# Performance work log

Measured on AMD Instinct MI355X. Metric: run time of the kernel, lower is better.

The kernel has to match this reference:

```python
import jax, jax.numpy as jnp
from jax import lax
import numpy as np

D_MODEL = 4096
BATCH = 8
SEQ = 2048
DEPTH = 1
DEC_BATCH = 32
DEC_SEQ = 16
PAST_LEN = 1024

CHUNK = 64
D_BRANCH = D_MODEL // 2
GMLP_CHUNK = 128
GMLP_GROUPS = 8
GMLP_GDIM = D_BRANCH // GMLP_GROUPS
N_HEADS = 16
HEAD_DIM = D_BRANCH // N_HEADS
PAST_CHUNKS = 8
BAND = (PAST_CHUNKS + 1) * CHUNK
WINDOW = PAST_CHUNKS * CHUNK
REL_CLIP = 128
PLE_DIM = 256
EPS = 1e-6
NEG_INF = -1e30


def _rmsnorm(x, g):
    xf = x.astype(jnp.float32)
    y = xf * lax.rsqrt(jnp.mean(xf * xf, axis=-1, keepdims=True) + EPS)
    return (y * g.astype(jnp.float32)).astype(x.dtype)


def _layernorm(x, g, b):
    xf = x.astype(jnp.float32)
    xc = xf - jnp.mean(xf, axis=-1, keepdims=True)
    y = xc * lax.rsqrt(jnp.mean(xc * xc, axis=-1, keepdims=True) + EPS)
    return (y * g.astype(jnp.float32) + b.astype(jnp.float32)).astype(x.dtype)


def _chunk_causal_mask(n):
    c = jnp.arange(n) // CHUNK
    return c[None, :] <= c[:, None]


def _rel_bias(rel_bias, d):
    idx = jnp.clip(d, -REL_CLIP, REL_CLIP) + REL_CLIP
    return jnp.take(rel_bias.astype(jnp.float32), idx, axis=1)


def _project_in(x, pre_g, w_in):
    h = _rmsnorm(x, pre_g)
    sizes = [D_BRANCH] * 7 + [D_MODEL] * 2
    offs = [int(o) for o in np.cumsum(sizes)[:-1]]
    return jnp.split(h @ w_in, offs, axis=-1)


def _gmlp_uv(u, v, ln_g, ln_b):
    u = jax.nn.gelu(u, approximate=False)
    vn = _layernorm(jax.nn.gelu(v, approximate=False), ln_g, ln_b)
    return u, vn


def _sgu_prompt(vn, w_s, b_s):
    B, S, _ = vn.shape
    n = S // GMLP_CHUNK
    w = jnp.where(_chunk_causal_mask(GMLP_CHUNK)[None], w_s, 0)
    vg = vn.reshape(B, n, GMLP_CHUNK, GMLP_GROUPS, GMLP_GDIM)
    out = jnp.einsum('gij,bnjgc->bnigc', w, vg) + b_s.T[None, None, :, :, None]
    return out.reshape(B, S, D_BRANCH)


def _sgu_sample(vn, w_s, b_s):
    B, T, _ = vn.shape
    w = jnp.where(_chunk_causal_mask(T)[None], w_s[:, :T, :T], 0)
    vg = vn.reshape(B, T, GMLP_GROUPS, GMLP_GDIM)
    out = jnp.einsum('gij,bjgc->bigc', w, vg) + b_s[:, :T].T[None, :, :, None]
    return out.reshape(B, T, D_BRANCH)


def _band_attention_prompt(q, k, v, rel_bias):
    B, S, H, Dh = q.shape
    n_c = S // CHUNK
    qc = (q * (Dh ** -0.5)).reshape(B, n_c, CHUNK, H, Dh)
    pad = ((0, 0), (WINDOW, 0), (0, 0), (0, 0))
    kc = jnp.pad(k, pad).reshape(B, n_c + PAST_CHUNKS, CHUNK, H, Dh)
    vc = jnp.pad(v, pad).reshape(B, n_c + PAST_CHUNKS, CHUNK, H, Dh)
    scores = jnp.concatenate(
        [jnp.einsum('bcqhd,bckhd->bhcqk', qc, kc[:, s:s + n_c]) for s in range(PAST_CHUNKS + 1)],
        axis=-1).astype(jnp.float32)
    q_off = jnp.arange(CHUNK)
    k_off = jnp.arange(BAND) - WINDOW
    bias = _rel_bias(rel_bias, q_off[:, None] - k_off[None, :])
    valid = (jnp.arange(n_c)[:, None] + (jnp.arange(BAND) // CHUNK)[None, :] - PAST_CHUNKS) >= 0
    scores = jnp.where(valid[None, None, :, None, :], scores + bias[None, :, None], NEG_INF)
    probs = jax.nn.softmax(scores, axis=-1).astype(v.dtype)
    out = jnp.einsum('bhcqk,bckhd->bcqhd', probs[..., :CHUNK], vc[:, 0:n_c])
    for s in range(1, PAST_CHUNKS + 1):
        out = out + jnp.einsum('bhcqk,bckhd->bcqhd',
                               probs[..., s * CHUNK:(s + 1) * CHUNK], vc[:, s:s + n_c])
    return out.reshape(B, S, H, Dh)


def _band_attention_sample(q, k_new, v_new, k_cache, v_cache, rel_bias):
    Dh = q.shape[-1]
    T = q.shape[1]
    Lc = k_cache.shape[1]
    keys = jnp.concatenate([k_cache, k_new], axis=1)
    vals = jnp.concatenate([v_cache, v_new], axis=1)
    scores = jnp.einsum('bqhd,bkhd->bhqk', q * (Dh ** -0.5), keys).astype(jnp.float32)
    k_off = jnp.concatenate([jnp.arange(Lc) - Lc, jnp.arange(T)])
    bias = _rel_bias(rel_bias, jnp.arange(T)[:, None] - k_off[None, :])
    probs = jax.nn.softmax(scores + bias[None], axis=-1).astype(vals.dtype)
    return jnp.einsum('bhqk,bkhd->bqhd', probs, vals)


def _merge_and_residual(x, y_a, y_b, g_a, g_b, w_up_a, w_up_b, w_out, post_g):
    m = jax.nn.sigmoid(g_a) * (y_a @ w_up_a) + jax.nn.sigmoid(g_b) * (y_b @ w_up_b)
    return x + _rmsnorm(m @ w_out, post_g)


def _ple(x, p, w_pg, w_pp):
    return x + jax.nn.sigmoid(x @ w_pg) * (p @ w_pp)


def _prompt_layer(x, p, pre_g, post_g, w_in, ln_g, ln_b, w_s, b_s, rel_bias,
                  w_up_a, w_up_b, w_out, w_pg, w_pp):
    B, S, _ = x.shape
    u, v, z_a, q, k, val, z_b, g_a, g_b = _project_in(x, pre_g, w_in)
    u, vn = _gmlp_uv(u, v, ln_g, ln_b)
    y_a = u * _sgu_prompt(vn, w_s, b_s) * jax.nn.silu(z_a)
    qh = q.reshape(B, S, N_HEADS, HEAD_DIM)
    kh = k.reshape(B, S, N_HEADS, HEAD_DIM)
    vh = val.reshape(B, S, N_HEADS, HEAD_DIM)
    y_b = _band_attention_prompt(qh, kh, vh, rel_bias).reshape(B, S, D_BRANCH) * jax.nn.silu(z_b)
    x = _merge_and_residual(x, y_a, y_b, g_a, g_b, w_up_a, w_up_b, w_out, post_g)
    x = _ple(x, p, w_pg, w_pp)
    keep = min(WINDOW, S)
    return x, kh[:, S - keep:], vh[:, S - keep:], vn[:, S - GMLP_CHUNK:]


def _sample_layer(x, p, k_cache, v_cache, pre_g, post_g, w_in, ln_g, ln_b, w_s, b_s, rel_bias,
                  w_up_a, w_up_b, w_out, w_pg, w_pp):
    B, T, _ = x.shape
    u, v, z_a, q, k, val, z_b, g_a, g_b = _project_in(x, pre_g, w_in)
    u, vn = _gmlp_uv(u, v, ln_g, ln_b)
    y_a = u * _sgu_sample(vn, w_s, b_s) * jax.nn.silu(z_a)
    qh = q.reshape(B, T, N_HEADS, HEAD_DIM)
    kh = k.reshape(B, T, N_HEADS, HEAD_DIM)
    vh = val.reshape(B, T, N_HEADS, HEAD_DIM)
    y_b = _band_attention_sample(qh, kh, vh, k_cache, v_cache, rel_bias).reshape(B, T, D_BRANCH)
    y_b = y_b * jax.nn.silu(z_b)
    x = _merge_and_residual(x, y_a, y_b, g_a, g_b, w_up_a, w_up_b, w_out, post_g)
    x = _ple(x, p, w_pg, w_pp)
    return x, kh, vh, vn


def setup_inputs(seed: int = 0) -> dict:
    key = jax.random.key(seed)
    ks = jax.random.split(key, 20)

    def nrm(k, shape, scale):
        return jax.random.normal(k, shape, jnp.float32) * scale

    cache_len = min(WINDOW, PAST_LEN)
    d_in = 7 * D_BRANCH + 2 * D_MODEL
    return {
        'x_prompt': nrm(ks[0], (BATCH, SEQ, D_MODEL), 1.0),
        'x_sample': nrm(ks[1], (DEC_BATCH, DEC_SEQ, D_MODEL), 1.0),
        'cache_attn_k': nrm(ks[2], (DEPTH, DEC_BATCH, cache_len, N_HEADS, HEAD_DIM), 1.0),
        'cache_attn_v': nrm(ks[3], (DEPTH, DEC_BATCH, cache_len, N_HEADS, HEAD_DIM), 1.0),
        'p_prompt': nrm(ks[4], (DEPTH, BATCH, SEQ, PLE_DIM), 1.0),
        'p_sample': nrm(ks[5], (DEPTH, DEC_BATCH, DEC_SEQ, PLE_DIM), 1.0),
        'norm_pre_g': 1.0 + nrm(ks[6], (DEPTH, D_MODEL), 0.01),
        'norm_post_g': 1.0 + nrm(ks[7], (DEPTH, D_MODEL), 0.01),
        'w_in': nrm(ks[8], (DEPTH, D_MODEL, d_in), D_MODEL ** -0.5),
        'gmlp_ln_g': 1.0 + nrm(ks[9], (DEPTH, D_BRANCH), 0.01),
        'gmlp_ln_b': nrm(ks[10], (DEPTH, D_BRANCH), 0.01),
        'gmlp_w_s': nrm(ks[11], (DEPTH, GMLP_GROUPS, GMLP_CHUNK, GMLP_CHUNK), 0.5 * GMLP_CHUNK ** -0.5),
        'gmlp_b_s': 1.0 + nrm(ks[12], (DEPTH, GMLP_GROUPS, GMLP_CHUNK), 0.01),
        'attn_rel_bias': nrm(ks[13], (DEPTH, N_HEADS, 2 * REL_CLIP + 1), 0.1),
        'w_up_a': nrm(ks[14], (DEPTH, D_BRANCH, D_MODEL), D_BRANCH ** -0.5),
        'w_up_b': nrm(ks[15], (DEPTH, D_BRANCH, D_MODEL), D_BRANCH ** -0.5),
        'w_out': nrm(ks[16], (DEPTH, D_MODEL, D_MODEL), D_MODEL ** -0.5),
        'w_ple_gate': nrm(ks[17], (DEPTH, D_MODEL, D_MODEL), D_MODEL ** -0.5),
        'w_ple_proj': nrm(ks[18], (DEPTH, PLE_DIM, D_MODEL), PLE_DIM ** -0.5),
    }


def reference(x_prompt, x_sample, cache_attn_k, cache_attn_v, p_prompt, p_sample,
              norm_pre_g, norm_post_g, w_in, gmlp_ln_g, gmlp_ln_b, gmlp_w_s, gmlp_b_s,
              attn_rel_bias, w_up_a, w_up_b, w_out, w_ple_gate, w_ple_proj):
    xp = x_prompt
    xs = x_sample
    kp_l, vp_l, ks_l, vs_l, gp_l, gs_l = [], [], [], [], [], []
    for i in range(DEPTH):
        xp, kp, vp, gp = _prompt_layer(
            xp, p_prompt[i], norm_pre_g[i], norm_post_g[i], w_in[i], gmlp_ln_g[i], gmlp_ln_b[i],
            gmlp_w_s[i], gmlp_b_s[i], attn_rel_bias[i], w_up_a[i], w_up_b[i], w_out[i],
            w_ple_gate[i], w_ple_proj[i])
        xs, kn, vn, gn = _sample_layer(
            xs, p_sample[i], cache_attn_k[i], cache_attn_v[i], norm_pre_g[i], norm_post_g[i],
            w_in[i], gmlp_ln_g[i], gmlp_ln_b[i], gmlp_w_s[i], gmlp_b_s[i], attn_rel_bias[i],
            w_up_a[i], w_up_b[i], w_out[i], w_ple_gate[i], w_ple_proj[i])
        kp_l.append(kp)
        vp_l.append(vp)
        ks_l.append(kn)
        vs_l.append(vn)
        gp_l.append(gp)
        gs_l.append(gn)
    new_k_prompt = jnp.stack(kp_l)
    new_v_prompt = jnp.stack(vp_l)
    new_k_sample = jnp.stack(ks_l)
    new_v_sample = jnp.stack(vs_l)
    gmlp_v_prompt = jnp.stack(gp_l)
    gmlp_v_sample = jnp.stack(gs_l)
    return (xp, xs, new_k_prompt, new_v_prompt, new_k_sample, new_v_sample, gmlp_v_prompt, gmlp_v_sample)
```

## Files before the change

### kernel.hip

```cpp
#include <hip/hip_runtime.h>
#include <cstdio>
#include <cstdint>

#ifndef MK_N_LAUNCHES
#define MK_N_LAUNCHES 1
#endif

constexpr int DM = 4096, DBR = 2048, NB = 8, SEQ = 2048, DECB = 32, DECT = 16;
constexpr int MP = NB * SEQ, MS = DECB * DECT, M = MP + MS;
constexpr int NIN = 7 * DBR + 2 * DM;
constexpr int NH = 16, HD = 128, PLE = 256, NGRP = 8, GCH = 128, GDIM = 256, CACHE = 512, NREL = 257;
constexpr float EPS = 1e-6f;
constexpr size_t OFF_Y = 0, OFF_KP = (size_t)M * DM, OFF_VP = OFF_KP + (size_t)NB * 512 * DBR, OFF_KS = OFF_VP + (size_t)NB * 512 * DBR,
                 OFF_VS = OFF_KS + (size_t)MS * DBR, OFF_GP = OFF_VS + (size_t)MS * DBR, OFF_GS = OFF_GP + (size_t)NB * GCH * DBR, OUT_TOTAL = OFF_GS + (size_t)MS * DBR;
constexpr size_t MiB = 1u << 20;
constexpr size_t WS_CTL = 0, CTL_ZERO_BYTES = 1 * MiB;
constexpr size_t WS_WIN = 1 * MiB, WS_WUA = 177 * MiB, WS_WUB = 193 * MiB, WS_WOUT = 209 * MiB, WS_WPG = 241 * MiB, WS_WPP = 273 * MiB, WS_WS = 275 * MiB, WS_PB = 276 * MiB;
constexpr size_t WS_H = 285 * MiB;
constexpr size_t WS_SEG = 417 * MiB;
constexpr size_t SEG2K = (size_t)M * DBR * 2;
constexpr size_t WS_P = 1143 * MiB, WS_SLAB = 1275 * MiB, WS_END = 1339 * MiB;
constexpr size_t WS_MBUF = WS_SEG, WS_T = WS_SEG + 2 * SEG2K, WS_X1B = WS_SEG + 4 * SEG2K;
static_assert(SEG2K == 66 * MiB && WS_SEG + 7 * SEG2K + 4 * SEG2K == WS_P && WS_H + 2 * SEG2K == WS_SEG, "ws map");
constexpr int CW_TMO = 0, CW_BAR = 4096;
// ... 28 lines not shown
    f32x2 e; e.x = __builtin_amdgcn_exp2f(s.x); e.y = __builtin_amdgcn_exp2f(s.y);
    const f32x2 m = v * (q * e), r = v - m;
    f32x2 o; o.x = v.x < 0.f ? m.x : r.x; o.y = v.y < 0.f ? m.y : r.y; return o;
}
__device__ __forceinline__ float wave_sum(float v) {
#pragma unroll
    for (int o = 1; o < 64; o <<= 1) v += __shfl_xor(v, o);
    return v;
}

namespace pg8 {
#define PG8_LAS __attribute__((address_space(3)))
typedef unsigned short bf16_t;
constexpr int BM = 256, BK = 64, HALF = 128, HTB = HALF * BK * 2, STAGE_BYTES = 8 * HTB, NXCD = 8, WGM = 8;
__host__ __device__ __forceinline__ int lds_byte(int r, int c) { const int st = (r >> 4) * 2 + (c >> 5), rr = r & 15, cc = c & 31, ob = rr * 64 + cc * 2; return st * 1024 + (ob ^ (((ob >> 9) & 1) << 5)); }
__host__ __device__ __forceinline__ void stage_rc(int b, int& R, int& C) { const int st = b / 1024, sb = b % 1024, swz = sb ^ (((sb >> 9) & 1) << 5); R = (st >> 1) * 16 + swz / 64; C = (st & 1) * 32 + (swz % 64) / 2; }
__host__ __device__ __forceinline__ int perm32(int rho) { const int n = rho >> 4, i = rho & 15; return 8 * (i >> 2) + 4 * n + (i & 3); }

struct Unit { int pm, pn, seg, kind, ks, nt; const char* a; const char* b; };
struct Order {
    const bf16_t *A, *Bt, *A2, *Bt2; int lda, ldb;
    int nMf, nN, nfull, G, c, nseg, ntf, nsub, nslice, nts, pm_sub0, nf_c, sub_first = 0;
    __device__ void init(const bf16_t* A_, const bf16_t* Bt_, const bf16_t* A2_, const bf16_t* Bt2_, int lda_, int ldb_, int Mfull, int N_, int Kseg, int nseg_, int G_, int c_, int Msub, int nslice_, int pm_sub0_) {
        A = A_; Bt = Bt_; A2 = A2_; Bt2 = Bt2_; lda = lda_; ldb = ldb_; nMf = Mfull / BM; nN = N_ / BM; nfull = nMf * nN; G = G_; c = c_; nseg = nseg_; ntf = Kseg / BK;
        nslice = nslice_; nsub = (Msub / BM) * nN * nslice_; nts = nslice_ ? (Kseg * nseg_ / nslice_) / BK : 0; pm_sub0 = pm_sub0_;
        nf_c = (c < nfull) ? (nfull - c + G - 1) / G : 0;
    }
    __device__ bool next(int i_, Unit& u) const {
        int i = i_; const size_t tA = (size_t)BM * lda * 2, tB = (size_t)BM * ldb * 2;
        const int ns_c = (c < nsub) ? (nsub - c + G - 1) / G : 0;
        if (sub_first) { if (i_ < ns_c) i = nf_c * nseg + i_; else { i = i_ - ns_c; if (i >= nf_c * nseg) return false; } }
        if (i < nf_c * nseg) {
            const int r = (nseg == 2) ? (i >> 1) : i; u.seg = (nseg == 2) ? (i & 1) : 0; u.kind = 0; u.ks = 0; u.nt = ntf;
            int wgid = r * G + c; { const int q = nfull / NXCD, rr = nfull % NXCD, xcd = wgid % NXCD, off = wgid / NXCD; wgid = (xcd < rr ? xcd * (q + 1) : rr * (q + 1) + (xcd - rr) * q) + off; }
            const int nig = WGM * nN, gid = wgid / nig, fm = gid * WGM, gsz = (nMf - fm) < WGM ? (nMf - fm) : WGM;
            u.pm = fm + ((wgid % nig) % gsz); u.pn = (wgid % nig) / gsz;
            u.a = (const char*)(u.seg ? A2 : A) + (size_t)u.pm * tA; u.b = (const char*)(u.seg ? Bt2 : Bt) + (size_t)u.pn * tB; return true;
        }
        const long sidx = (long)(nf_c + (i - nf_c * nseg)) * G + c - nfull;
        if (sidx >= nsub) return false;
        const int s = (int)sidx, ks = s % nslice, tile = s / nslice, sps = nslice / nseg;
        u.kind = 1; u.ks = ks; u.nt = nts; u.pn = tile % nN; u.pm = pm_sub0 + tile / nN; u.seg = ks / sps;
        const size_t kofs = (size_t)(ks % sps) * nts * BK * 2;
        u.a = (const char*)(u.seg ? A2 : A) + (size_t)u.pm * tA + kofs; u.b = (const char*)(u.seg ? Bt2 : Bt) + (size_t)u.pn * tB + kofs; return true;
    }
};

template <class Epi, bool ALIGN_EPI = true>
__device__ __forceinline__ void gemm_phase(PG8_LAS unsigned char* lds, const Order& S, const Epi& E) {
    const int tid = threadIdx.x, wid = __builtin_amdgcn_readfirstlane(tid >> 6), lane = tid & 63, wr = wid >> 2, wc = wid & 3, fr = lane & 15, fq = lane >> 4;
    unsigned voffA[2], voffB[2];
#pragma unroll
    for (int i = 0; i < 2; ++i) { int R, C; stage_rc(tid * 16 + i * 8192, R, C); const int Rb = Epi::PERM ? ((R & ~31) + perm32(R & 31)) : R;
        voffA[i] = (unsigned)(R * S.lda + C) * 2u; voffB[i] = (unsigned)(Rb * S.ldb + C) * 2u; }
    const size_t kstep = (size_t)(BK * 2);
    const size_t hstepA = (size_t)HALF * S.lda * 2, hstepB = (size_t)HALF * S.ldb * 2;
    const unsigned ldsw = (unsigned)wid * 1024u;
    const int aoff = lds_byte(wr * 64 + fr, fq * 8), boff = lds_byte(wc * 32 + fr, fq * 8);
#define PG8_SA(b, h) (((b) * 2 + (h)) * HTB)
#define PG8_SB(b, h) ((4 + (b) * 2 + (h)) * HTB)
#define PG8_STAGE(bufoff, gbase, voff) do { _Pragma("unroll") for (int _i = 0; _i < 2; ++_i) \
        __builtin_amdgcn_global_load_lds((const unsigned*)((const char*)(gbase) + (voff)[_i]), (PG8_LAS unsigned*)(lds + (bufoff) + ldsw + _i * 8192), 16, 0, 0); } while (0)
#define PG8_LDA(dst, b, h) do { _Pragma("unroll") for (int m = 0; m < 4; ++m) _Pragma("unroll") for (int k = 0; k < 2; ++k) dst[m][k] = *(const PG8_LAS bf16x8*)(lds + PG8_SA(b, h) + aoff + m * 2048 + k * 1024); } while (0)
#define PG8_LDB(dst, b, h) do { _Pragma("unroll") for (int n = 0; n < 2; ++n) _Pragma("unroll") for (int k = 0; k < 2; ++k) dst[n][k] = *(const PG8_LAS bf16x8*)(lds + PG8_SB(b, h) + boff + n * 2048 + k * 1024); } while (0)
#define PG8_MMA(ai, bj, At, Bt) do { __builtin_amdgcn_sched_barrier(0); __builtin_amdgcn_s_setprio(1); _Pragma("unroll") for (int m = 0; m < 4; ++m) _Pragma("unroll") for (int n = 0; n < 2; ++n) _Pragma("unroll") for (int k = 0; k < 2; ++k) \
        acc[ai][bj][m][n] = __builtin_amdgcn_mfma_f32_16x16x32_bf16(Bt[n][k], At[m][k], acc[ai][bj][m][n], 0, 0, 0); __builtin_amdgcn_s_setprio(0); __builtin_amdgcn_sched_barrier(0); } while (0)
#define PG8_WAIT_V(n) asm volatile("s_waitcnt vmcnt(" #n ")" ::: "memory")
#define PG8_WAIT_L(n) asm volatile("s_waitcnt lgkmcnt(" #n ")" ::: "memory")
#define PG8_BAR __builtin_amdgcn_s_barrier()
#define PG8_SCHED __builtin_amdgcn_sched_barrier(0)
    Unit cur, nxt; int ui = 0;
    if (!S.next(0, cur)) return;
    f32x4 acc[2][2][4][2];
#pragma unroll
    for (int a = 0; a < 2; ++a)
#pragma unroll
        for (int b = 0; b < 2; ++b)
#pragma unroll
            for (int m = 0; m < 4; ++m)
#pragma unroll
                for (int n = 0; n < 2; ++n) acc[a][b][m][n] = (f32x4){0.f, 0.f, 0.f, 0.f};
    bf16x8 At[4][2], B0[2][2], B1[2][2];
    const char* cA = cur.a; const char* cB = cur.b;
    const int xr = S.c & 7;
#define PG8_ROTB(nt_) ((size_t)((((xr * (nt_)) >> 3) & ~1)) * kstep)
    size_t rb = PG8_ROTB(cur.nt);
    PG8_STAGE(PG8_SB(0, 0), cB + rb, voffB); PG8_STAGE(PG8_SB(0, 1), cB + rb + hstepB, voffB); PG8_STAGE(PG8_SA(0, 0), cA + rb, voffA); PG8_STAGE(PG8_SA(0, 1), cA + rb + hstepA, voffA);
    if (wr == 1) PG8_BAR;
    PG8_WAIT_V(2); PG8_BAR;
    PG8_STAGE(PG8_SB(1, 0), cB + rb + kstep, voffB); PG8_STAGE(PG8_SA(1, 0), cA + rb + kstep, voffA); PG8_STAGE(PG8_SB(1, 1), cB + rb + hstepB + kstep, voffB);
    PG8_WAIT_V(6); PG8_BAR;
    for (;;) {
        const bool has_next = S.next(ui + 1, nxt);
        const char* nA = has_next ? nxt.a : cA; const char* nB = has_next ? nxt.b : cB;
        const int nt = cur.nt;
        const size_t kmask = (size_t)nt * kstep - 1, nrb = has_next ? PG8_ROTB(nxt.nt) : rb;
        for (int t = 0; t < nt; t += 2) {
            const bool last = (t == nt - 2);
            const size_t o1 = ((size_t)(t + 1) * kstep + rb) & kmask, o2 = ((size_t)(t + 2) * kstep + rb) & kmask;
            const char* a1 = cA + o1;
            const char* a2 = last ? nA + nrb : cA + o2; const char* b2 = last ? nB + nrb : cB + o2;
            const char* a3 = a2 + kstep; const char* b3 = b2 + kstep;
            PG8_LDB(B0, 0, 0); PG8_LDB(B1, 0, 1); PG8_SCHED; PG8_LDA(At, 0, 0); PG8_STAGE(PG8_SA(1, 1), a1 + hstepA, voffA);
            PG8_WAIT_V(8); PG8_WAIT_L(0); PG8_BAR; PG8_MMA(0, 0, At, B0); PG8_MMA(0, 1, At, B1); PG8_BAR; PG8_SCHED;
            PG8_LDA(At, 0, 1); PG8_STAGE(PG8_SB(0, 0), b2, voffB); PG8_STAGE(PG8_SB(0, 1), b2 + hstepB, voffB); PG8_STAGE(PG8_SA(0, 0), a2, voffA);
            PG8_WAIT_V(8); PG8_WAIT_L(0); PG8_BAR; PG8_MMA(1, 0, At, B0); PG8_MMA(1, 1, At, B1); PG8_BAR; PG8_SCHED;
            PG8_LDB(B0, 1, 0); PG8_LDB(B1, 1, 1); PG8_SCHED; PG8_LDA(At, 1, 0); PG8_STAGE(PG8_SA(0, 1), a2 + hstepA, voffA);
            PG8_WAIT_V(8); PG8_WAIT_L(0); PG8_BAR; PG8_MMA(0, 0, At, B0); PG8_MMA(0, 1, At, B1); PG8_BAR; PG8_SCHED;
            PG8_LDA(At, 1, 1); PG8_STAGE(PG8_SB(1, 0), b3, voffB); PG8_STAGE(PG8_SB(1, 1), b3 + hstepB, voffB); PG8_STAGE(PG8_SA(1, 0), a3, voffA);
            PG8_WAIT_V(8); PG8_WAIT_L(0); PG8_BAR; PG8_MMA(1, 0, At, B0); PG8_MMA(1, 1, At, B1); PG8_BAR; PG8_SCHED;
        }
        if (ALIGN_EPI) { if (wr == 0) PG8_BAR; }
        E(acc, cur, wr, wc, fr, fq);
        if (!has_next) break;
        if (!(Epi::TWOSEG && nxt.seg == 1)) {
#pragma unroll
        for (int a = 0; a < 2; ++a)
#pragma unroll
            for (int b = 0; b < 2; ++b)
#pragma unroll
                for (int m = 0; m < 4; ++m)
#pragma unroll
                    for (int n = 0; n < 2; ++n) acc[a][b][m][n] = (f32x4){0.f, 0.f, 0.f, 0.f};
        }
        cur = nxt; cA = nA; cB = nB; rb = nrb; ++ui;
        if (ALIGN_EPI) { if (wr == 1) PG8_BAR; }
    }
    PG8_WAIT_V(0);
    if (!ALIGN_EPI) { if (wr == 0) PG8_BAR; }
    PG8_BAR;
#undef PG8_ROTB
#undef PG8_SA
#undef PG8_SB
#undef PG8_STAGE
#undef PG8_LDA
#undef PG8_LDB
#undef PG8_MMA
#undef PG8_WAIT_V
#undef PG8_WAIT_L
#undef PG8_BAR
#undef PG8_SCHED
}

template <bool PERM_>
__device__ __forceinline__ void slab_store(const f32x4 (&acc)[2][2][4][2], const Unit& u, int wr, int wc, int fr, int fq, bf16_t* slab, int pm_sub0, const bf16_t* Gt, const bf16_t* Gt2 = nullptr) {
    const int rloc = (u.pm - pm_sub0) * BM + wr * 64 + fr, grow = u.pm * BM + wr * 64 + fr;
    bf16_t* sb = slab + (size_t)u.ks * (512 * DM);
#pragma unroll
    for (int ai = 0; ai < 2; ++ai)
#pragma unroll
        for (int m = 0; m < 4; ++m) {
#pragma unroll
            for (int bj = 0; bj < 2; ++bj) {
                if (PERM_) { const int col = u.pn * BM + bj * HALF + wc * 32 + 8 * fq; f32x4 v0 = acc[ai][bj][m][0], v1 = acc[ai][bj][m][1];
                    if (Gt) { const v4u b = *(const v4u*)(Gt + (size_t)(grow + ai * HALF + m * 16) * DM + col); v0 *= (f32x4){bf_lo(b.x), bf_hi(b.x), bf_lo(b.y), bf_hi(b.y)}; v1 *= (f32x4){bf_lo(b.z), bf_hi(b.z), bf_lo(b.w), bf_hi(b.w)}; }
                    if (Gt2) { const v4u b = *(const v4u*)(Gt2 + (size_t)(grow + ai * HALF + m * 16) * DM + col); v0 *= (f32x4){bf_lo(b.x), bf_hi(b.x), bf_lo(b.y), bf_hi(b.y)}; v1 *= (f32x4){bf_lo(b.z), bf_hi(b.z), bf_lo(b.w), bf_hi(b.w)}; }
                    v4u w; w.x = cvt_pk_bf16(v0[0], v0[1]); w.y = cvt_pk_bf16(v0[2], v0[3]); w.z = cvt_pk_bf16(v1[0], v1[1]); w.w = cvt_pk_bf16(v1[2], v1[3]);
                    *(v4u*)(sb + (size_t)(rloc + ai * HALF + m * 16) * DM + col) = w; }
                else {
#pragma unroll
                    for (int n = 0; n < 2; ++n) { const int col = u.pn * BM + bj * HALF + wc * 32 + 16 * n + 4 * fq; const f32x4 v = acc[ai][bj][m][n];
                        v2u w; w.x = cvt_pk_bf16(v[0], v[1]); w.y = cvt_pk_bf16(v[2], v[3]); *(v2u*)(sb + (size_t)(rloc + ai * HALF + m * 16) * DM + col) = w; } }
            }
            asm volatile("" ::: "memory"); }
}
struct EpiStore {
    static constexpr bool PERM = true, TWOSEG = false;
    bf16_t* O; int ldc; bf16_t* slab; int pm_sub0;
    __device__ __forceinline__ void operator()(f32x4 (&acc)[2][2][4][2], const Unit& u, int wr, int wc, int fr, int fq) const {
        if (u.kind == 1) { slab_store<true>(acc, u, wr, wc, fr, fq, slab, pm_sub0, nullptr); return; }
        const int row0 = u.pm * BM + wr * 64 + fr, col0 = u.pn * BM + wc * 32 + 8 * fq;
#pragma unroll
        for (int ai = 0; ai < 2; ++ai)
#pragma unroll
            for (int m = 0; m < 4; ++m) { bf16_t* rowp = O + (size_t)(row0 + ai * HALF + m * 16) * ldc + col0;
#pragma unroll
                for (int bj = 0; bj < 2; ++bj) { const f32x4 v0 = acc[ai][bj][m][0], v1 = acc[ai][bj][m][1];
                    v4u w; w.x = cvt_pk_bf16(v0[0], v0[1]); w.y = cvt_pk_bf16(v0[2], v0[3]); w.z = cvt_pk_bf16(v1[0], v1[1]); w.w = cvt_pk_bf16(v1[2], v1[3]);
                    *(v4u*)(rowp + bj * HALF) = w; } }
    }
};
struct EpiIn {
    static constexpr bool PERM = true, TWOSEG = false;
    bf16_t* seg0; float* out;
    template <int ACT, bool F32OUT>
    __device__ __forceinline__ void run(const f32x4 (&acc)[2][2][4][2], bf16_t* O, int ldc, int row0, int col0, float* fo) const {
#pragma unroll
        for (int ai = 0; ai < 2; ++ai)
#pragma unroll
            for (int m = 0; m < 4; ++m) { bf16_t* rowp = O + (size_t)(row0 + ai * HALF + m * 16) * ldc + col0;
#pragma unroll
                for (int bj = 0; bj < 2; ++bj) { f32x4 v0 = acc[ai][bj][m][0], v1 = acc[ai][bj][m][1];
                    if (F32OUT) { float* fp = fo + (size_t)(ai * HALF + m * 16) * DBR + bj * HALF; *(f32x4*)fp = v0; *(f32x4*)(fp + 4) = v1; }
                    if (ACT == 1) { f32x2 a = gelu_pk((f32x2){v0[0], v0[1]}), b = gelu_pk((f32x2){v0[2], v0[3]}), c = gelu_pk((f32x2){v1[0], v1[1]}), d = gelu_pk((f32x2){v1[2], v1[3]});
                        v0 = (f32x4){a.x, a.y, b.x, b.y}; v1 = (f32x4){c.x, c.y, d.x, d.y}; }
                    if (ACT == 2) {
#pragma unroll
                        for (int j = 0; j < 4; ++j) { v0[j] = silu_f(v0[j]); v1[j] = silu_f(v1[j]); } }
                    if (ACT == 3) {
#pragma unroll
                        for (int j = 0; j < 4; ++j) { v0[j] = sigmoid_f(v0[j]); v1[j] = sigmoid_f(v1[j]); } }
                    v4u w; w.x = cvt_pk_bf16(v0[0], v0[1]); w.y = cvt_pk_bf16(v0[2], v0[3]); w.z = cvt_pk_bf16(v1[0], v1[1]); w.w = cvt_pk_bf16(v1[2], v1[3]);
                    *(v4u*)(rowp + bj * HALF) = w; } }
    }
    template <int KIND  >
    __device__ __forceinline__ void run_pair(const f32x4 (&acc)[2][2][4][2], bf16_t* O1, bf16_t* O2, int ldc, int row0, int ch0) const {
#pragma unroll
        for (int ai = 0; ai < 2; ++ai)
#pragma unroll
            for (int m = 0; m < 4; ++m) { const size_t ro = (size_t)(row0 + ai * HALF + m * 16) * ldc + ch0;
#pragma unroll
                for (int bj = 0; bj < 2; ++bj) { const f32x4 v0 = acc[ai][bj][m][0], v1 = acc[ai][bj][m][1];
                    if (KIND == 0) { const f32x2 a = gelu_pk((f32x2){v0[0], v0[1]}), b = gelu_pk((f32x2){v0[2], v0[3]});
                        v2u w; w.x = cvt_pk_bf16(a.x * silu_f(v1[0]), a.y * silu_f(v1[1])); w.y = cvt_pk_bf16(b.x * silu_f(v1[2]), b.y * silu_f(v1[3]));
                        *(v2u*)(O1 + ro + bj * (HALF / 2)) = w; }
                    else { float r[4], sb[4];
#pragma unroll
                        for (int j = 0; j < 4; ++j) { const float ea = __builtin_amdgcn_exp2f(-1.4426950408889634f * v0[j]), eb = __builtin_amdgcn_exp2f(-1.4426950408889634f * v1[j]);
                            sb[j] = __builtin_amdgcn_rcpf(1.0f + eb); r[j] = (1.0f + eb) * __builtin_amdgcn_rcpf(1.0f + ea); }
                        v2u w1, w2; w1.x = cvt_pk_bf16(r[0], r[1]); w1.y = cvt_pk_bf16(r[2], r[3]); w2.x = cvt_pk_bf16(sb[0], sb[1]); w2.y = cvt_pk_bf16(sb[2], sb[3]);
                        *(v2u*)(O1 + ro + bj * (HALF / 2)) = w1; *(v2u*)(O2 + ro + bj * (HALF / 2)) = w2; } } }
    }
    __device__ __forceinline__ void operator()(f32x4 (&acc)[2][2][4][2], const Unit& u, int wr, int wc, int fr, int fq) const {
        const int pn = u.pn, rloc = wr * 64 + fr, row0 = u.pm * BM + rloc;
        if (pn >= 56) { const int ch0 = (pn - 56) * HALF + wc * 16 + 4 * fq;
            run_pair<1>(acc, seg0 + (size_t)7 * M * DBR, seg0 + (size_t)7 * M * DBR + (size_t)M * DM, DM, row0, ch0); return; }
        if (pn < 16) { run_pair<0>(acc, seg0, nullptr, DBR, row0, pn * HALF + wc * 16 + 4 * fq); return; }
        if (pn < 24) { run<1, false>(acc, seg0 + (size_t)M * DBR, DBR, row0, (pn - 16) * BM + wc * 32 + 8 * fq, nullptr); return; }
        const int s = pn >> 3, col0 = (pn & 7) * BM + wc * 32 + 8 * fq; bf16_t* O = seg0 + (size_t)s * M * DBR;
        if (s == 6) { run<2, false>(acc, O, DBR, row0, col0, nullptr); return; }
        if (s == 3) { run<0, false>(acc, O, DBR, row0, col0, nullptr); return; }
        const int pm = u.pm; float* fo = nullptr;
        if (pm >= 64) fo = out + (s == 4 ? OFF_KS : OFF_VS) + (size_t)((pm - 64) * BM + rloc) * DBR + col0;
        else if ((pm & 7) >= 6) fo = out + (s == 4 ? OFF_KP : OFF_VP) + (size_t)((pm >> 3) * 512 + ((pm & 7) - 6) * BM + rloc) * DBR + col0;
        if (fo) run<0, true>(acc, O, DBR, row0, col0, fo); else run<0, false>(acc, O, DBR, row0, col0, nullptr);
    }
};
struct EpiMerge {
    static constexpr bool PERM = true, TWOSEG = true;
    const bf16_t* SGA; const bf16_t* SGB; bf16_t* O;
    __device__ __forceinline__ void operator()(f32x4 (&acc)[2][2][4][2], const Unit& u, int wr, int wc, int fr, int fq) const {
        const int row0 = u.pm * BM + wr * 64 + fr, col0 = u.pn * BM + wc * 32 + 8 * fq;
#define MG_OFF(it) ((size_t)(row0 + ((it) >> 2) * HALF + ((it) & 3) * 16) * DM + col0)
        if (u.seg == 0) {
            v4u ga[2][2];
            { const size_t off = MG_OFF(0); ga[0][0] = *(const v4u*)(SGA + off); ga[0][1] = *(const v4u*)(SGA + off + HALF); }
#pragma unroll
            for (int it = 0; it < 8; ++it) { const int ai = it >> 2, m = it & 3, cb = it & 1, nb = cb ^ 1;
                if (it + 1 < 8) { const size_t off = MG_OFF(it + 1); ga[nb][0] = *(const v4u*)(SGA + off); ga[nb][1] = *(const v4u*)(SGA + off + HALF); }
                asm volatile("" ::: "memory");
#pragma unroll
                for (int bj = 0; bj < 2; ++bj) { const v4u a = ga[cb][bj];
                    acc[ai][bj][m][0] *= (f32x4){bf_lo(a.x), bf_hi(a.x), bf_lo(a.y), bf_hi(a.y)}; acc[ai][bj][m][1] *= (f32x4){bf_lo(a.z), bf_hi(a.z), bf_lo(a.w), bf_hi(a.w)}; }
                asm volatile("" ::: "memory"); }
        } else {
            v4u gb[2][2];
            { const size_t off = MG_OFF(0); gb[0][0] = *(const v4u*)(SGB + off); gb[0][1] = *(const v4u*)(SGB + off + HALF); }
#pragma unroll
            for (int it = 0; it < 8; ++it) { const int ai = it >> 2, m = it & 3, cb = it & 1, nb = cb ^ 1;
                if (it + 1 < 8) { const size_t off = MG_OFF(it + 1); gb[nb][0] = *(const v4u*)(SGB + off); gb[nb][1] = *(const v4u*)(SGB + off + HALF); }
                asm volatile("" ::: "memory");
                const size_t off = MG_OFF(it);
#pragma unroll
                for (int bj = 0; bj < 2; ++bj) { const v4u b = gb[cb][bj];
                    const f32x4 v0 = acc[ai][bj][m][0] * (f32x4){bf_lo(b.x), bf_hi(b.x), bf_lo(b.y), bf_hi(b.y)}, v1 = acc[ai][bj][m][1] * (f32x4){bf_lo(b.z), bf_hi(b.z), bf_lo(b.w), bf_hi(b.w)};
                    v4u w; w.x = cvt_pk_bf16(v0[0], v0[1]); w.y = cvt_pk_bf16(v0[2], v0[3]); w.z = cvt_pk_bf16(v1[0], v1[1]); w.w = cvt_pk_bf16(v1[2], v1[3]);
                    *(v4u*)(O + off + bj * HALF) = w; }
                asm volatile("" ::: "memory"); }
        }
#undef MG_OFF
    }
};
struct EpiMergeSub {
    static constexpr bool PERM = true, TWOSEG = false;
    const bf16_t* SGA; const bf16_t* SGB; bf16_t* slab; int pm_sub0;
    __device__ __forceinline__ void operator()(f32x4 (&acc)[2][2][4][2], const Unit& u, int wr, int wc, int fr, int fq) const {
        slab_store<true>(acc, u, wr, wc, fr, fq, slab, pm_sub0, SGB, u.seg ? nullptr : SGA);
    }
};
struct EpiFinal {
    static constexpr bool PERM = false, TWOSEG = false;
    float* Y; const bf16_t* P; bf16_t* slab; int pm_sub0; const bf16_t* XB;
    __device__ __forceinline__ void operator()(f32x4 (&acc)[2][2][4][2], const Unit& u, int wr, int wc, int fr, int fq) const {
        if (u.kind == 1) { slab_store<false>(acc, u, wr, wc, fr, fq, slab, pm_sub0, nullptr); return; }
        const int row0 = u.pm * BM + wr * 64 + fr, col0 = u.pn * BM + wc * 32 + 4 * fq;
#define FN_OFF(it) ((size_t)(row0 + ((it) >> 2) * HALF + ((it) & 3) * 16) * DM + col0)
        v2u xv[2][4], pv[2][4];
        { const size_t off = FN_OFF(0);
#pragma unroll
          for (int q = 0; q < 4; ++q) { const size_t o2 = off + (q >> 1) * HALF + (q & 1) * 16; xv[0][q] = *(const v2u*)(XB + o2); pv[0][q] = *(const v2u*)(P + o2); } }
#pragma unroll
        for (int it = 0; it < 8; ++it) { const int ai = it >> 2, m = it & 3, cb = it & 1, nb = cb ^ 1;
            if (it + 1 < 8) { const size_t off = FN_OFF(it + 1);
#pragma unroll
                for (int q = 0; q < 4; ++q) { const size_t o2 = off + (q >> 1) * HALF + (q & 1) * 16; xv[nb][q] = *(const v2u*)(XB + o2); pv[nb][q] = *(const v2u*)(P + o2); } }
            asm volatile("" ::: "memory");
            const size_t off = FN_OFF(it);
#pragma unroll
            for (int q = 0; q < 4; ++q) { const int bj = q >> 1, n = q & 1; const size_t o2 = off + bj * HALF + n * 16; const v2u x1 = xv[cb][q], p = pv[cb][q]; const f32x4 a = acc[ai][bj][m][n];
                f32x4 y; y[0] = bf_lo(x1.x) + sigmoid_f(a[0]) * bf_lo(p.x); y[1] = bf_hi(x1.x) + sigmoid_f(a[1]) * bf_hi(p.x); y[2] = bf_lo(x1.y) + sigmoid_f(a[2]) * bf_lo(p.y); y[3] = bf_hi(x1.y) + sigmoid_f(a[3]) * bf_hi(p.y);
                *(f32x4*)(Y + o2) = y; }
            asm volatile("" ::: "memory"); }
#undef FN_OFF
    }
};
}

namespace att {
constexpr float SCALE = 0.08838834764831845f, THR = 8.f;
constexpr int SHM = 16384;
constexpr int OFF_V = 0, OFF_K = 2 * SHM, OFF_TAB = 4 * SHM, OFF_WS = 4 * SHM + 2048, LDS_NEED = OFF_WS + 8 * 256;
#define KSWZ(row, colB) ((row) * 256 + ((colB) ^ (((row) & 7) << 4)))
#define SBAR() __builtin_amdgcn_sched_barrier(0)
__device__ __forceinline__ int v_st(int k, int c) { const int kk = (k & ~0xC) | ((k & 4) << 1) | ((k & 8) >> 1); return ((kk >> 3) * 4 + (c >> 5)) * 512 + ((kk & 7) * 32 + (c & 31)) * 2; }
__device__ __forceinline__ int v_rd_base(int lane) { return ((lane & 3) << 3) | (((lane >> 2) & 3) << 6) | (((lane >> 4) & 1) << 5) | (((lane >> 5) & 1) << 8); }
// ... 370 lines not shown
#pragma unroll
    for (int j = 0; j < 8; ++j) { const int n = (lane >> 3) + 8 * j; const LAS float* s = scr + (8 * c) * 65 + n;
        v4u o; o.x = cvt_pk_bf16(s[0 * 65], s[1 * 65]); o.y = cvt_pk_bf16(s[2 * 65], s[3 * 65]); o.z = cvt_pk_bf16(s[4 * 65], s[5 * 65]); o.w = cvt_pk_bf16(s[6 * 65], s[7 * 65]);
        *(v4u*)(WT + (size_t)(n0 + n) * K + k0 + 8 * c) = o; }
    LDS_WAIT(); asm volatile("" ::: "memory");
}
#define RMS_LOAD(V, xrow_) do { const f32x4* xr_ = (const f32x4*)(xrow_) + lane; _Pragma("unroll") for (int j = 0; j < 16; ++j) V[j] = xr_[64 * j]; } while (0)
#define RMS_PROC(V, orow_) do { float s_ = 0.f; _Pragma("unroll") for (int j = 0; j < 16; ++j) s_ += (V[j].x * V[j].x + V[j].y * V[j].y) + (V[j].z * V[j].z + V[j].w * V[j].w); \
        const float r_ = 1.0f / sqrtf(wave_sum(s_) * (1.f / DM) + EPS); v2u* o8_ = (v2u*)(orow_) + lane; \
        _Pragma("unroll") for (int j = 0; j < 16; ++j) { const f32x4 gg = ((const LAS f32x4*)gl)[lane + 64 * j]; v2u w; w.x = cvt_pk_bf16(V[j].x * r_ * gg.x, V[j].y * r_ * gg.y); w.y = cvt_pk_bf16(V[j].z * r_ * gg.z, V[j].w * r_ * gg.w); o8_[64 * j] = w; } } while (0)

struct Args { const float* in[19]; float* out; unsigned char* ws; int ph_lo, ph_hi, li, pad; };

__global__ void __launch_bounds__(NWAVES * 64, 2) fwd_kernel(Args args) {
    extern __shared__ __attribute__((aligned(16))) unsigned char lds_raw[];
    LAS unsigned char* lds = (LAS unsigned char*)lds_raw;
    const int tid = threadIdx.x, lane = tid & 63, wave = __builtin_amdgcn_readfirstlane(tid >> 6);
    const int G = gridDim.x, bx = blockIdx.x;
    const int vcu = (G % 8 == 0) ? (bx % 8) * (G / 8) + bx / 8 : bx;
    unsigned char* ws = args.ws;
    gu32* ctl = (gu32*)(ws + WS_CTL);
    const float* x_prompt = args.in[0]; const float* x_sample = args.in[1]; const float* cache_k = args.in[2]; const float* cache_v = args.in[3];
    const float* p_prompt = args.in[4]; const float* p_sample = args.in[5]; const float* pre_g = args.in[6]; const float* post_g = args.in[7];
    const float* w_in = args.in[8]; const float* ln_g = args.in[9]; const float* ln_b = args.in[10]; const float* w_s = args.in[11]; const float* b_s = args.in[12];
    const float* rel_bias = args.in[13]; const float* w_up_a = args.in[14]; const float* w_up_b = args.in[15]; const float* w_out = args.in[16];
    const float* w_pg = args.in[17]; const float* w_pp = args.in[18];
    float* out = args.out;
    bf16* WIN_T = (bf16*)(ws + WS_WIN); bf16* WUA_T = (bf16*)(ws + WS_WUA); bf16* WUB_T = (bf16*)(ws + WS_WUB); bf16* WOUT_T = (bf16*)(ws + WS_WOUT);
    bf16* WPG_T = (bf16*)(ws + WS_WPG); bf16* WPP_T = (bf16*)(ws + WS_WPP); bf16* WSM = (bf16*)(ws + WS_WS); bf16* PB = (bf16*)(ws + WS_PB);
    bf16* HB = (bf16*)(ws + WS_H); bf16* YA = (bf16*)(ws + WS_H); bf16* YB = (bf16*)(ws + WS_H + SEG2K);
    bf16* SEG = (bf16*)(ws + WS_SEG);
    bf16* GU = SEG; bf16* GV = SEG + (size_t)M * DBR; bf16* SZA = SEG + (size_t)2 * M * DBR; bf16* QB = SEG + (size_t)3 * M * DBR; bf16* KB = SEG + (size_t)4 * M * DBR;
    bf16* VB = SEG + (size_t)5 * M * DBR; bf16* SZB = SEG + (size_t)6 * M * DBR; bf16* SGA = SEG + (size_t)7 * M * DBR; bf16* SGB = SGA + (size_t)M * DM;
    bf16* SLAB = (bf16*)(ws + WS_SLAB); bf16* PBUF = (bf16*)(ws + WS_P); bf16* MBUF = (bf16*)(ws + WS_MBUF); bf16* TB = (bf16*)(ws + WS_T); bf16* X1B = (bf16*)(ws + WS_X1B);

    for (int u = tid; u < (LDS_BYTES - LDSCTL_OFF) / 4; u += NWAVES * 64) ((LAS unsigned*)(lds + LDSCTL_OFF))[u] = 0u;
    __syncthreads();
    volatile LAS unsigned* MISC = (volatile LAS unsigned*)(lds + MISC_OFF);
    XcdBarrier bar; bar.bar = (unsigned*)(ctl + CW_BAR); bar.x = 0; bar.st = nullptr;
    if (N_LAUNCHES == 1) bar = xcd_barrier_post((unsigned*)(ctl + CW_BAR), MISC + 8);
#define GRID_BAR() do { if (N_LAUNCHES == 1) xcd_barrier(bar); } while (0)
    const int lo = args.ph_lo, hi = args.ph_hi;
#define IN(k) (lo <= (k) && (k) < hi)
#define BOTH(k) (IN(k) && IN((k) + 1))
    const int gw = vcu * NWAVES + wave, NGW = G * NWAVES;

    if (IN(0)) {
        LAS float* scr = (LAS float*)(lds + wave * (64 * 65 * 4));
        constexpr int I_IN = (DM / 64) * (NIN / 64), I_UP = (DBR / 64) * (DM / 64), I_SQ = (DM / 64) * (DM / 64), I_PP = (PLE / 64) * (DM / 64);
        constexpr int NITEMS = I_IN + 2 * I_UP + 2 * I_SQ + I_PP;
        for (int it = gw; it < NITEMS; it += NGW) {
            int r = it;
            if (r < I_IN) { transpose_item<true>(w_in, DM, NIN, WIN_T, scr, r, lane); continue; } r -= I_IN;
            if (r < I_UP) { transpose_item<false>(w_up_a, DBR, DM, WUA_T, scr, r, lane); continue; } r -= I_UP;
            if (r < I_UP) { transpose_item<false>(w_up_b, DBR, DM, WUB_T, scr, r, lane); continue; } r -= I_UP;
            if (r < I_SQ) { transpose_item<false>(w_out, DM, DM, WOUT_T, scr, r, lane); continue; } r -= I_SQ;
            if (r < I_SQ) { transpose_item<false>(w_pg, DM, DM, WPG_T, scr, r, lane); continue; } r -= I_SQ;
            transpose_item<false>(w_pp, PLE, DM, WPP_T, scr, r, lane);
        }
        { __syncthreads();
          LAS float* gl = (LAS float*)lds;
          for (int i = tid; i < DM / 4; i += NWAVES * 64) ((LAS f32x4*)gl)[i] = ((const f32x4*)pre_g)[i];
          __syncthreads();
#define XROW(m_) ((m_) < MP ? x_prompt + (size_t)(m_) * DM : x_sample + (size_t)((m_) - MP) * DM)
          const int m0 = (NGW == 2048 ? ((gw + 1024) & 2047) : gw);
          f32x4 va[16], vb[16];
          if (m0 < M) RMS_LOAD(va, XROW(m0));
          for (int m = m0; m < M; m += 2 * NGW) {
              if (m + NGW < M) RMS_LOAD(vb, XROW(m + NGW));
              asm volatile("" ::: "memory");
              RMS_PROC(va, HB + (size_t)m * DM);
              if (m + NGW < M) { if (m + 2 * NGW < M) RMS_LOAD(va, XROW(m + 2 * NGW));
                  asm volatile("" ::: "memory");
                  RMS_PROC(vb, HB + (size_t)(m + NGW) * DM); } }
#undef XROW
        }
        { const int gt = vcu * 512 + tid, NT_ = G * 512;
          for (int i = gt; i < M * PLE / 4; i += NT_) { const int m = (i * 4) / PLE; const f32x4 v = (m < MP) ? ((const f32x4*)p_prompt)[i] : ((const f32x4*)p_sample)[i - MP * PLE / 4];
              v2u w; w.x = cvt_pk_bf16(v.x, v.y); w.y = cvt_pk_bf16(v.z, v.w); ((v2u*)PB)[i] = w; }
          for (int i = gt; i < NGRP * GCH * GCH; i += NT_) { const int ii = (i >> 7) & 127, jj = i & 127; const float v = ((jj >> 6) <= (ii >> 6)) ? w_s[i] : 0.f; WSM[i] = (bf16)(cvt_pk_bf16(v, 0.f) & 0xffffu); } }
        if (BOTH(0)) GRID_BAR();
    }
    if (IN(1)) {
        pg8::Order S; S.init(HB, WIN_T, HB, WIN_T, DM, DM, M, NIN, DM, 1, G, bx, 0, 0, 0);
        pg8::EpiIn E{SEG, out};
        pg8::gemm_phase<pg8::EpiIn, false>(lds + RING_OFF, S, E);
        if (BOTH(1)) GRID_BAR();
    }
    if (IN(2)) {
        f32x4 lg[4][2], lb[4][2];
#pragma unroll
        for (int j = 0; j < 4; ++j) { const int c = (lane + 64 * j) * 8; lg[j][0] = *(const f32x4*)(ln_g + c); lg[j][1] = *(const f32x4*)(ln_g + c + 4); lb[j][0] = *(const f32x4*)(ln_b + c); lb[j][1] = *(const f32x4*)(ln_b + c + 4); }
        for (int m = gw; m < M; m += NGW) {
            v4u* rp = (v4u*)(GV + (size_t)m * DBR) + lane;
            float v[32]; float s = 0.f;
#pragma unroll
            for (int j = 0; j < 4; ++j) { const v4u w = rp[64 * j]; v[8 * j + 0] = bf_lo(w.x); v[8 * j + 1] = bf_hi(w.x); v[8 * j + 2] = bf_lo(w.y); v[8 * j + 3] = bf_hi(w.y);
                v[8 * j + 4] = bf_lo(w.z); v[8 * j + 5] = bf_hi(w.z); v[8 * j + 6] = bf_lo(w.w); v[8 * j + 7] = bf_hi(w.w); }
#pragma unroll
            for (int j = 0; j < 32; ++j) s += v[j];
            const float mean = wave_sum(s) * (1.f / DBR); float s2 = 0.f;
#pragma unroll
            for (int j = 0; j < 32; ++j) { v[j] -= mean; s2 += v[j] * v[j]; }
            const float rstd = 1.0f / sqrtf(wave_sum(s2) * (1.f / DBR) + EPS);
            float* fo = nullptr;
            if (m >= MP) fo = out + OFF_GS + (size_t)(m - MP) * DBR; else if ((m & (SEQ - 1)) >= SEQ - GCH) fo = out + OFF_GP + (size_t)((m >> 11) * GCH + (m & (SEQ - 1)) - (SEQ - GCH)) * DBR;
#pragma unroll
            for (int j = 0; j < 4; ++j) { const int c = (lane + 64 * j) * 8; const f32x4 g0 = lg[j][0], g1 = lg[j][1], b0 = lb[j][0], b1 = lb[j][1];
                f32x4 y0, y1; y0[0] = v[8 * j + 0] * rstd * g0[0] + b0[0]; y0[1] = v[8 * j + 1] * rstd * g0[1] + b0[1]; y0[2] = v[8 * j + 2] * rstd * g0[2] + b0[2]; y0[3] = v[8 * j + 3] * rstd * g0[3] + b0[3];
                y1[0] = v[8 * j + 4] * rstd * g1[0] + b1[0]; y1[1] = v[8 * j + 5] * rstd * g1[1] + b1[1]; y1[2] = v[8 * j + 6] * rstd * g1[2] + b1[2]; y1[3] = v[8 * j + 7] * rstd * g1[3] + b1[3];
                if (fo) { *(f32x4*)(fo + c) = y0; *(f32x4*)(fo + c + 4) = y1; }
                v4u w; w.x = cvt_pk_bf16(y0[0], y0[1]); w.y = cvt_pk_bf16(y0[2], y0[3]); w.z = cvt_pk_bf16(y1[0], y1[1]); w.w = cvt_pk_bf16(y1[2], y1[3]); rp[64 * j] = w; }
        }
        __syncthreads();
        { pg8::Order S; S.init(PB, WPP_T, PB, WPP_T, PLE, PLE, M, DM, PLE, 1, G, bx, 0, 0, 0);
          pg8::EpiStore E{PBUF, DM, nullptr, 0};
          pg8::gemm_phase<pg8::EpiStore>(lds + RING_OFF, S, E); }
        if (BOTH(2)) GRID_BAR();
    }
    if (IN(3)) {
        att::prompt_units((char*)lds_raw, QB, KB, VB, SZB, YB, rel_bias, bx, G, NB * NH * 8);
        for (int it = bx; it < DECB * NH; it += G) att::sample_unit((char*)lds_raw, QB, KB, VB, SZB, YB, cache_k, cache_v, rel_bias, it >> 4, it & 15);
        for (int it = bx; it < NB * 16 * NGRP; it += G) sgu::prompt_unit(lds, GV, GU, YA, WSM, b_s, it >> 7, (it >> 3) & 15, it & 7);
        for (int it = bx; it < DECB * 4; it += (G == 256 ? 128 : G)) { if (G == 256 && bx >= 128) break; sgu::sample_unit(GV, GU, YA, w_s, b_s, it >> 2, it & 3); }
        if (BOTH(3)) GRID_BAR();
    }
    if (IN(4)) {
        { pg8::Order S; S.init(YA, WUA_T, YB, WUB_T, DBR, DBR, MP, DM, DBR, 2, G, bx, 0, 0, 0);
          pg8::EpiMerge E{SGA, SGB, MBUF};
          pg8::gemm_phase<pg8::EpiMerge>(lds + RING_OFF, S, E); }
        { pg8::Order S; S.init(YA, WUA_T, YB, WUB_T, DBR, DBR, 0, DM, DBR, 2, G, bx, MS, 8, MP / 256);
          pg8::EpiMergeSub E{SGA, SGB, SLAB, MP / 256};
          pg8::gemm_phase<pg8::EpiMergeSub>(lds + RING_OFF, S, E); }
        GRID_BAR();
        for (int i = vcu * 512 + tid; i < MS * DM / 8; i += G * 512) { f32x4 a0 = {0.f, 0.f, 0.f, 0.f}, a1 = a0;
#pragma unroll
            for (int k = 0; k < 8; ++k) { const v4u p = *(const v4u*)(SLAB + (size_t)k * (MS * DM) + (size_t)i * 8); a0 += (f32x4){bf_lo(p.x), bf_hi(p.x), bf_lo(p.y), bf_hi(p.y)}; a1 += (f32x4){bf_lo(p.z), bf_hi(p.z), bf_lo(p.w), bf_hi(p.w)}; }
            v4u w; w.x = cvt_pk_bf16(a0[0], a0[1]); w.y = cvt_pk_bf16(a0[2], a0[3]); w.z = cvt_pk_bf16(a1[0], a1[1]); w.w = cvt_pk_bf16(a1[2], a1[3]);
            *(v4u*)(MBUF + (size_t)MP * DM + (size_t)i * 8) = w; }
        if (BOTH(4)) GRID_BAR();
    }
    if (IN(5)) {
        pg8::Order S; S.init(MBUF, WOUT_T, MBUF, WOUT_T, DM, DM, MP, DM, DM, 1, G, bx, MS, 8, MP / 256); S.sub_first = bx & 1;
        pg8::EpiStore E{TB, DM, SLAB, MP / 256};
        pg8::gemm_phase<pg8::EpiStore>(lds + RING_OFF, S, E);
        if (BOTH(5)) GRID_BAR();
    }
    if (IN(6)) {
        f32x4 pg[8][2];
#pragma unroll
        for (int j = 0; j < 8; ++j) { const int c = (lane + 64 * j) * 8; pg[j][0] = *(const f32x4*)(post_g + c); pg[j][1] = *(const f32x4*)(post_g + c + 4); }
        const bool deal = (NGW == 2048); const int own_s = deal && gw < MS;
        const int r0 = deal ? (gw < MS ? gw * 5 : MS * 5 + (gw - MS) * 9) : gw, nrow = deal ? (gw < MS ? 6 : 9) : (M - gw + NGW - 1) / NGW;
        for (int j = 0; j < nrow; ++j) {
            const int m = deal ? ((own_s && j == 0) ? MP + gw : r0 + j - own_s) : gw + j * NGW;
            const float* xrow = m < MP ? x_prompt + (size_t)m * DM : x_sample + (size_t)(m - MP) * DM;
            f32x4 t0[8], t1[8], x0[8], x1[8]; float s = 0.f;
#pragma unroll
            for (int j = 0; j < 8; ++j) { const int c = (lane + 64 * j) * 8; x0[j] = *(const f32x4*)(xrow + c); x1[j] = *(const f32x4*)(xrow + c + 4); }
            if (m >= MP) {
#pragma unroll
                for (int j = 0; j < 8; ++j) { const int c = (lane + 64 * j) * 8; f32x4 a0 = {0.f, 0.f, 0.f, 0.f}, a1 = a0;
#pragma unroll
                    for (int k = 0; k < 8; ++k) { const v4u p = *(const v4u*)(SLAB + (size_t)k * (MS * DM) + (size_t)(m - MP) * DM + c); a0 += (f32x4){bf_lo(p.x), bf_hi(p.x), bf_lo(p.y), bf_hi(p.y)}; a1 += (f32x4){bf_lo(p.z), bf_hi(p.z), bf_lo(p.w), bf_hi(p.w)}; }
                    t0[j] = a0; t1[j] = a1; }
            } else {
                const v4u* tp = (const v4u*)(TB + (size_t)m * DM) + lane; v4u tw[8];
#pragma unroll
                for (int j = 0; j < 8; ++j) tw[j] = tp[64 * j];
// ... 56 lines not shown
```

Baseline: 4.832 ms.

## Split input projection GEMM into prompt and sample passes, drop K-rotation

Removes the per-CTA K-offset rotation used to spread concurrent loads across the K dimension, so every tile now walks K from zero. The big input-projection GEMM is split into two sequential passes, one for the prompt rows and one for the sample rows, with a row-tile offset passed to the epilogue so output addressing stays correct. This is meant to give better tile scheduling and load balance for the small sample slab and to simplify address arithmetic. In exchange, CTAs may hit the same K addresses at the same time (channel or bank contention), and the second pass adds a tail with little work per CTA.

```diff
diff --git a/kernel.hip b/kernel.hip
--- a/kernel.hip
+++ b/kernel.hip
@@ -134,24 +134,19 @@
                 for (int n = 0; n < 2; ++n) acc[a][b][m][n] = (f32x4){0.f, 0.f, 0.f, 0.f};
     bf16x8 At[4][2], B0[2][2], B1[2][2];
     const char* cA = cur.a; const char* cB = cur.b;
-    const int xr = S.c & 7;
-#define PG8_ROTB(nt_) ((size_t)((((xr * (nt_)) >> 3) & ~1)) * kstep)
-    size_t rb = PG8_ROTB(cur.nt);
-    PG8_STAGE(PG8_SB(0, 0), cB + rb, voffB); PG8_STAGE(PG8_SB(0, 1), cB + rb + hstepB, voffB); PG8_STAGE(PG8_SA(0, 0), cA + rb, voffA); PG8_STAGE(PG8_SA(0, 1), cA + rb + hstepA, voffA);
+    PG8_STAGE(PG8_SB(0, 0), cB, voffB); PG8_STAGE(PG8_SB(0, 1), cB + hstepB, voffB); PG8_STAGE(PG8_SA(0, 0), cA, voffA); PG8_STAGE(PG8_SA(0, 1), cA + hstepA, voffA);
     if (wr == 1) PG8_BAR;
     PG8_WAIT_V(2); PG8_BAR;
-    PG8_STAGE(PG8_SB(1, 0), cB + rb + kstep, voffB); PG8_STAGE(PG8_SA(1, 0), cA + rb + kstep, voffA); PG8_STAGE(PG8_SB(1, 1), cB + rb + hstepB + kstep, voffB);
+    PG8_STAGE(PG8_SB(1, 0), cB + kstep, voffB); PG8_STAGE(PG8_SA(1, 0), cA + kstep, voffA); PG8_STAGE(PG8_SB(1, 1), cB + hstepB + kstep, voffB);
     PG8_WAIT_V(6); PG8_BAR;
     for (;;) {
         const bool has_next = S.next(ui + 1, nxt);
         const char* nA = has_next ? nxt.a : cA; const char* nB = has_next ? nxt.b : cB;
         const int nt = cur.nt;
-        const size_t kmask = (size_t)nt * kstep - 1, nrb = has_next ? PG8_ROTB(nxt.nt) : rb;
         for (int t = 0; t < nt; t += 2) {
             const bool last = (t == nt - 2);
-            const size_t o1 = ((size_t)(t + 1) * kstep + rb) & kmask, o2 = ((size_t)(t + 2) * kstep + rb) & kmask;
-            const char* a1 = cA + o1;
-            const char* a2 = last ? nA + nrb : cA + o2; const char* b2 = last ? nB + nrb : cB + o2;
+            const char* a1 = cA + (size_t)(t + 1) * kstep;
+            const char* a2 = last ? nA : cA + (size_t)(t + 2) * kstep; const char* b2 = last ? nB : cB + (size_t)(t + 2) * kstep;
             const char* a3 = a2 + kstep; const char* b3 = b2 + kstep;
             PG8_LDB(B0, 0, 0); PG8_LDB(B1, 0, 1); PG8_SCHED; PG8_LDA(At, 0, 0); PG8_STAGE(PG8_SA(1, 1), a1 + hstepA, voffA);
             PG8_WAIT_V(8); PG8_WAIT_L(0); PG8_BAR; PG8_MMA(0, 0, At, B0); PG8_MMA(0, 1, At, B1); PG8_BAR; PG8_SCHED;
@@ -175,13 +170,12 @@
 #pragma unroll
                     for (int n = 0; n < 2; ++n) acc[a][b][m][n] = (f32x4){0.f, 0.f, 0.f, 0.f};
         }
-        cur = nxt; cA = nA; cB = nB; rb = nrb; ++ui;
+        cur = nxt; cA = nA; cB = nB; ++ui;
         if (ALIGN_EPI) { if (wr == 1) PG8_BAR; }
     }
     PG8_WAIT_V(0);
     if (!ALIGN_EPI) { if (wr == 0) PG8_BAR; }
     PG8_BAR;
-#undef PG8_ROTB
 #undef PG8_SA
 #undef PG8_SB
 #undef PG8_STAGE
@@ -234,7 +228,7 @@
 };
 struct EpiIn {
     static constexpr bool PERM = true, TWOSEG = false;
-    bf16_t* seg0; float* out;
+    bf16_t* seg0; float* out; int pmo;
     template <int ACT, bool F32OUT>
     __device__ __forceinline__ void run(const f32x4 (&acc)[2][2][4][2], bf16_t* O, int ldc, int row0, int col0, float* fo) const {
 #pragma unroll
@@ -274,7 +268,7 @@
                         *(v2u*)(O1 + ro + bj * (HALF / 2)) = w1; *(v2u*)(O2 + ro + bj * (HALF / 2)) = w2; } } }
     }
     __device__ __forceinline__ void operator()(f32x4 (&acc)[2][2][4][2], const Unit& u, int wr, int wc, int fr, int fq) const {
-        const int pn = u.pn, rloc = wr * 64 + fr, row0 = u.pm * BM + rloc;
+        const int pn = u.pn, pm = u.pm + pmo, rloc = wr * 64 + fr, row0 = pm * BM + rloc;
         if (pn >= 56) { const int ch0 = (pn - 56) * HALF + wc * 16 + 4 * fq;
             run_pair<1>(acc, seg0 + (size_t)7 * M * DBR, seg0 + (size_t)7 * M * DBR + (size_t)M * DM, DM, row0, ch0); return; }
         if (pn < 16) { run_pair<0>(acc, seg0, nullptr, DBR, row0, pn * HALF + wc * 16 + 4 * fq); return; }
@@ -282,7 +276,7 @@
         const int s = pn >> 3, col0 = (pn & 7) * BM + wc * 32 + 8 * fq; bf16_t* O = seg0 + (size_t)s * M * DBR;
         if (s == 6) { run<2, false>(acc, O, DBR, row0, col0, nullptr); return; }
         if (s == 3) { run<0, false>(acc, O, DBR, row0, col0, nullptr); return; }
-        const int pm = u.pm; float* fo = nullptr;
+        float* fo = nullptr;
         if (pm >= 64) fo = out + (s == 4 ? OFF_KS : OFF_VS) + (size_t)((pm - 64) * BM + rloc) * DBR + col0;
         else if ((pm & 7) >= 6) fo = out + (s == 4 ? OFF_KP : OFF_VP) + (size_t)((pm >> 3) * 512 + ((pm & 7) - 6) * BM + rloc) * DBR + col0;
         if (fo) run<0, true>(acc, O, DBR, row0, col0, fo); else run<0, false>(acc, O, DBR, row0, col0, nullptr);
@@ -819,9 +813,13 @@
         if (BOTH(0)) GRID_BAR();
     }
     if (IN(1)) {
-        pg8::Order S; S.init(HB, WIN_T, HB, WIN_T, DM, DM, M, NIN, DM, 1, G, bx, 0, 0, 0);
-        pg8::EpiIn E{SEG, out};
-        pg8::gemm_phase<pg8::EpiIn, false>(lds + RING_OFF, S, E);
+#pragma unroll 1
+        for (int pass = 0; pass < 2; ++pass) {
+            const int pmo = pass ? MP / 256 : 0; const bf16* Ap = HB + (size_t)pmo * 256 * DM;
+            pg8::Order S; S.init(Ap, WIN_T, Ap, WIN_T, DM, DM, pass ? MS : MP, NIN, DM, 1, G, bx, 0, 0, 0);
+            pg8::EpiIn E{SEG, out, pmo};
+            pg8::gemm_phase<pg8::EpiIn, false>(lds + RING_OFF, S, E);
+        }
         if (BOTH(1)) GRID_BAR();
     }
     if (IN(2)) {
```

New measurement: 4.757 ms. No clear change (-1.6%).
